# Optimization experiments

Measured on AMD Instinct MI355X. Metric: run time of the kernel, lower is better.

The kernel has to match this reference:

```python
"""Hybrid Fourier / gated-linear-attention diffusion backbone: one inference step.

Trunk of DEPTH interleaved layers. Layer l runs three sub-layers:
  half-step SwiGLU FFN (residual weight 1/2)
  -> token mixer (l mod 2): 0 = FNet-style Fourier mixing over 4 channel groups,
     1 = bidirectional chunked GLA (gated linear attention, low-rank decay gates)
  -> half-step SwiGLU FFN (residual weight 1/2).
Every sub-layer: x + w * gate * RMSNorm_post(f(RMSNorm_pre(x) * (1 + scale) + shift)),
with (shift, scale, gate) per sub-layer from SiLU(cond) @ ada_w[l] + ada_b[l].
Context tokens use cond = c_ctx and see only context; latent tokens use cond = c.
The Fourier mixer treats context and latent as separate sequences; the GLA latent
scans (forward and backward) start from the final context scan state of their direction.
Latent q/k of GLA get axial 2-D rotary positions (row = t // GRID_W, col = t % GRID_W);
context carries no position.

Inputs:
  x_prompt  (BATCH, SEQ, D_MODEL)          context tokens of new requests
  x_sample  (DEC_BATCH, DEC_SEQ, D_MODEL)  noisy latent grid tokens
  state_gla (DEC_BATCH, N_GLA_LAYERS, 2, GLA_HEADS, HEAD_K, HEAD_V) cached final context
            scan states of every GLA layer (axis 2: 0 = forward, 1 = backward direction)
  c         (DEC_BATCH, D_MODEL) conditioning of the latent requests
  c_ctx     (D_MODEL,) learned context modulation vector
  weights (see setup_inputs)
Outputs (tuple):
  y_prompt      (BATCH, SEQ, D_MODEL)
  y_sample      (DEC_BATCH, DEC_SEQ, D_MODEL)
  new_state_gla (BATCH, N_GLA_LAYERS, 2, GLA_HEADS, HEAD_K, HEAD_V)
"""
import jax, jax.numpy as jnp
from jax import lax

D_MODEL = 2048
BATCH = 16
SEQ = 256
DEPTH = 2
DEC_BATCH = 2
DEC_SEQ = 1024

GRID_W = 64
N_MIXERS = 2
N_FOURIER_LAYERS = (DEPTH + 1) // 2
N_GLA_LAYERS = DEPTH // 2
N_MOD = 9
D_FF = 5632
FOURIER_GROUPS = 4
FOURIER_GROUP_W = D_MODEL // FOURIER_GROUPS
GLA_HEADS = 4
DK_TOT = D_MODEL // 2
DV_TOT = D_MODEL
HEAD_K = DK_TOT // GLA_HEADS
HEAD_V = DV_TOT // GLA_HEADS
GATE_RANK = 16
GATE_TAU = 16.0
CHUNK = 64
ROPE_PAIRS = HEAD_K // 4
ROPE_BASE = 10000.0
EPS = 1e-6
GLA_IN_COLS = 4 * DK_TOT + 2 * DV_TOT + 2 * GATE_RANK
GLA_SPLITS = [DK_TOT, 2 * DK_TOT, 3 * DK_TOT, 4 * DK_TOT, 4 * DK_TOT + DV_TOT,
              4 * DK_TOT + 2 * DV_TOT, 4 * DK_TOT + 2 * DV_TOT + GATE_RANK]


def rms_norm(x, g):
    xf = x.astype(jnp.float32)
    y = xf * lax.rsqrt(jnp.mean(xf * xf, axis=-1, keepdims=True) + EPS)
    return (y * g.astype(jnp.float32)).astype(x.dtype)


def modulation(cond, w, b):
    m = jax.nn.silu(cond) @ w + b
    return m.reshape(cond.shape[0], N_MOD, D_MODEL)


def pre_mod(x, g, m, k):
    return rms_norm(x, g) * (1 + m[:, 3 * k + 1, None, :]) + m[:, 3 * k, None, :]


def post_add(x, out, g, m, k, w):
    return x + w * m[:, 3 * k + 2, None, :] * rms_norm(out, g)


def swiglu(h, w_gu, w_down):
    gate, up = jnp.split(h @ w_gu, 2, axis=-1)
    return (jax.nn.silu(gate) * up) @ w_down


def fourier_mix(h, w):
    B, T, _ = h.shape
    hg = h.astype(jnp.float32).reshape(B, T, FOURIER_GROUPS, FOURIER_GROUP_W)
    f = jnp.fft.fft2(hg, axes=(1, 3), norm='ortho').real
    return f.reshape(B, T, D_MODEL).astype(h.dtype) @ w


def axial_rope(rows):
    row = jnp.repeat(jnp.arange(rows), GRID_W).astype(jnp.float32)
    col = jnp.tile(jnp.arange(GRID_W), rows).astype(jnp.float32)
    inv = ROPE_BASE ** (-jnp.arange(ROPE_PAIRS, dtype=jnp.float32) / ROPE_PAIRS)
    ang = jnp.concatenate([row[:, None] * inv, col[:, None] * inv], axis=-1)
    return jnp.cos(ang), jnp.sin(ang)


def apply_rope(x, rope):
    cos, sin = rope
    c = cos[None, :, None, :]
    s = sin[None, :, None, :]
    xr = x.astype(jnp.float32).reshape(x.shape[:-1] + (HEAD_K // 2, 2))
    xe, xo = xr[..., 0], xr[..., 1]
    out = jnp.stack([xe * c - xo * s, xe * s + xo * c], axis=-1)
    return out.reshape(x.shape).astype(x.dtype)


def gla_scan(q, k, v, g, s0):
    B, T, H, _ = q.shape
    n = T // CHUNK

    def chunks(a):
        return a.astype(jnp.float32).reshape(B, n, CHUNK, H, a.shape[-1]).transpose(1, 0, 3, 2, 4)

    causal = jnp.tril(jnp.ones((CHUNK, CHUNK), dtype=bool))[:, :, None]

    def step(S, inp):
        qc, kc, vc, gc = inp
        b = jnp.cumsum(gc, axis=2)
        o_inter = jnp.einsum('bhik,bhkv->bhiv', qc * jnp.exp(b), S)
        diff = b[:, :, :, None, :] - b[:, :, None, :, :]
        decay = jnp.exp(jnp.where(causal, diff, -jnp.inf))
        scores = jnp.einsum('bhik,bhjk,bhijk->bhij', qc, kc, decay)
        o = o_inter + jnp.einsum('bhij,bhjv->bhiv', scores, vc)
        b_last = b[:, :, -1:, :]
        S = jnp.exp(b_last[:, :, 0, :, None]) * S + jnp.einsum(
            'bhjk,bhjv->bhkv', kc * jnp.exp(b_last - b), vc)
        return S, o

    S, o = lax.scan(step, s0.astype(jnp.float32), (chunks(q), chunks(k), chunks(v), chunks(g)))
    o = o.transpose(1, 0, 3, 2, 4).reshape(B, T, H, v.shape[-1])
    return o.astype(v.dtype), S.astype(v.dtype)


def gla_mix(h, w_in, wg_up, b_g, g_norm, w_out, s0, rope):
    B, T, _ = h.shape
    qf, kf, qb, kb, v, r, lr_f, lr_b = jnp.split(h @ w_in, GLA_SPLITS, axis=-1)

    def heads(a):
        return a.reshape(B, T, GLA_HEADS, -1)

    qf, kf, qb, kb, v, r = (heads(a) for a in (qf, kf, qb, kb, v, r))
    if rope is not None:
        qf, kf, qb, kb = (apply_rope(a, rope) for a in (qf, kf, qb, kb))

    def log_decay(lr, d):
        return heads(jax.nn.log_sigmoid((lr @ wg_up[d] + b_g[d]).astype(jnp.float32)) / GATE_TAU)

    scale = HEAD_K ** -0.5
    o_f, s_f = gla_scan(qf * scale, kf, v, log_decay(lr_f, 0), s0[:, 0])

    def flip(a):
        return jnp.flip(a, axis=1)

    o_b, s_b = gla_scan(flip(qb) * scale, flip(kb), flip(v), flip(log_decay(lr_b, 1)), s0[:, 1])
    o = rms_norm(o_f + flip(o_b), g_norm) * jax.nn.silu(r)
    return o.reshape(B, T, DV_TOT) @ w_out, jnp.stack([s_f, s_b], axis=1)


def trunk(x, cond, gla_init, rope, ada_w, ada_b, norm_pre, norm_post, ffn_w_gate_up,
          ffn_w_down, fourier_w, gla_w_in, gla_w_gate_up, gla_b_gate, gla_norm, gla_w_out):
    B = x.shape[0]
    states = []
    for l in range(DEPTH):
        m = modulation(cond, ada_w[l], ada_b[l])
        h = pre_mod(x, norm_pre[l, 0], m, 0)
        x = post_add(x, swiglu(h, ffn_w_gate_up[l, 0], ffn_w_down[l, 0]), norm_post[l, 0], m, 0, 0.5)
        h = pre_mod(x, norm_pre[l, 1], m, 1)
        j = l // N_MIXERS
        if l % N_MIXERS == 0:
            out = fourier_mix(h, fourier_w[j])
        else:
            if gla_init is None:
                s0 = jnp.zeros((B, 2, GLA_HEADS, HEAD_K, HEAD_V), x.dtype)
            else:
                s0 = gla_init[:, j]
            out, st = gla_mix(h, gla_w_in[j], gla_w_gate_up[j], gla_b_gate[j], gla_norm[j],
                              gla_w_out[j], s0, rope)
            states.append(st)
        x = post_add(x, out, norm_post[l, 1], m, 1, 1.0)
        h = pre_mod(x, norm_pre[l, 2], m, 2)
        x = post_add(x, swiglu(h, ffn_w_gate_up[l, 1], ffn_w_down[l, 1]), norm_post[l, 2], m, 2, 0.5)
    return x, states


def setup_inputs(seed: int = 0) -> dict:
    key = jax.random.key(seed)
    ks = jax.random.split(key, 17)
    f32 = jnp.float32
    nrm = lambda k, s, sc: jax.random.normal(k, s, f32) * sc
    return {
        'x_prompt': nrm(ks[0], (BATCH, SEQ, D_MODEL), 1.0),
        'x_sample': nrm(ks[1], (DEC_BATCH, DEC_SEQ, D_MODEL), 1.0),
        'state_gla': nrm(ks[2], (DEC_BATCH, N_GLA_LAYERS, 2, GLA_HEADS, HEAD_K, HEAD_V), 0.5),
        'c': nrm(ks[3], (DEC_BATCH, D_MODEL), 1.0),
        'c_ctx': nrm(ks[4], (D_MODEL,), 1.0),
        'ada_w': nrm(ks[5], (DEPTH, D_MODEL, N_MOD * D_MODEL), 0.5 * D_MODEL ** -0.5),
        'ada_b': nrm(ks[6], (DEPTH, N_MOD * D_MODEL), 0.02),
        'norm_pre': 1.0 + nrm(ks[7], (DEPTH, 3, D_MODEL), 0.02),
        'norm_post': 1.0 + nrm(ks[8], (DEPTH, 3, D_MODEL), 0.02),
        'ffn_w_gate_up': nrm(ks[9], (DEPTH, 2, D_MODEL, 2 * D_FF), D_MODEL ** -0.5),
        'ffn_w_down': nrm(ks[10], (DEPTH, 2, D_FF, D_MODEL), D_FF ** -0.5),
        'fourier_w': nrm(ks[11], (N_FOURIER_LAYERS, D_MODEL, D_MODEL), D_MODEL ** -0.5),
        'gla_w_in': nrm(ks[12], (N_GLA_LAYERS, D_MODEL, GLA_IN_COLS), D_MODEL ** -0.5),
        'gla_w_gate_up': nrm(ks[13], (N_GLA_LAYERS, 2, GATE_RANK, DK_TOT), GATE_RANK ** -0.5),
        'gla_b_gate': nrm(ks[14], (N_GLA_LAYERS, 2, DK_TOT), 0.1),
        'gla_norm': 1.0 + nrm(ks[15], (N_GLA_LAYERS, HEAD_V), 0.02),
        'gla_w_out': nrm(ks[16], (N_GLA_LAYERS, DV_TOT, D_MODEL), DV_TOT ** -0.5),
    }


def reference(x_prompt, x_sample, state_gla, c, c_ctx, ada_w, ada_b, norm_pre, norm_post,
              ffn_w_gate_up, ffn_w_down, fourier_w, gla_w_in, gla_w_gate_up, gla_b_gate,
              gla_norm, gla_w_out):
    y_prompt, ctx_states = trunk(x_prompt, c_ctx[None, :], None, None, ada_w, ada_b, norm_pre,
                                 norm_post, ffn_w_gate_up, ffn_w_down, fourier_w, gla_w_in,
                                 gla_w_gate_up, gla_b_gate, gla_norm, gla_w_out)
    new_state_gla = jnp.stack(ctx_states, axis=1)
    rows = x_sample.shape[1] // GRID_W
    rope = axial_rope(rows)
    y_sample, _ = trunk(x_sample, c, state_gla, rope, ada_w, ada_b, norm_pre, norm_post,
                        ffn_w_gate_up, ffn_w_down, fourier_w, gla_w_in, gla_w_gate_up,
                        gla_b_gate, gla_norm, gla_w_out)
    return (y_prompt, y_sample, new_state_gla)
```

## Files before the change

kernel.hip:

```cpp
#include <hip/hip_runtime.h>
#include <hip/hip_cooperative_groups.h>
#include <cstdio>
#include <cstdint>
namespace cg = cooperative_groups;

#define LAS __attribute__((address_space(3)))
typedef unsigned short bf16_t;
typedef short bf16x8 __attribute__((ext_vector_type(8)));
typedef float f32x4 __attribute__((ext_vector_type(4)));
typedef float f32x2 __attribute__((ext_vector_type(2)));
typedef unsigned u32x4 __attribute__((ext_vector_type(4)));
typedef unsigned u32x2 __attribute__((ext_vector_type(2)));

constexpr int D = 2048, FF = 5632, NCTX = 4096, MROWS = 6144, NMOD = 9 * D;
constexpr int PLD = 6400;
constexpr float EPS = 1e-6f;
constexpr int LDS_BYTES = 157696 + 64, LDS_BARST = 157696;

constexpr size_t MiB = 1u << 20;
constexpr size_t WS_PTRTAB = 32768;
constexpr size_t WS_MOD = 1 * MiB, WS_SQ = 2 * MiB, WS_EL = 3 * MiB, WS_FCT = 4 * MiB, WS_CTC = 5 * MiB, WS_CTL = 6 * MiB;
constexpr size_t WS_LR = 11 * MiB;
constexpr size_t WS_COMB = 12 * MiB;
constexpr size_t WS_W1 = 16 * MiB, WS_W2 = 192 * MiB, WS_FW = 280 * MiB, WS_WO = 288 * MiB, WS_WA = 296 * MiB, WS_WV = 322 * MiB;
// ... 259 lines not shown
#define XB_XSUB(j)  (1280 + 64 * (j))
#define XB_XGEN(j)  (2304 + 64 * (j))
#define XB_TOP      3328
#define XB_TOPGEN   3392
#define XCD_BAR_WORDS 3456
#define XB_SPIN_CAP (1u << 18)
__device__ __forceinline__ unsigned xb_ld(unsigned* p)              { return __hip_atomic_load(p, __ATOMIC_RELAXED, __HIP_MEMORY_SCOPE_AGENT); }
__device__ __forceinline__ unsigned xb_add(unsigned* p, unsigned v) { return __hip_atomic_fetch_add(p, v, __ATOMIC_RELAXED, __HIP_MEMORY_SCOPE_AGENT); }
__device__ __forceinline__ unsigned xb_xcc_id() { return (unsigned)__builtin_amdgcn_s_getreg((3 << 11) | 20) & 0xFu; }
#define XB_SPIN(cond, bar) do { unsigned _sp = 0; while (cond) { __builtin_amdgcn_s_sleep(1); \
    if ((++_sp & 255u) == 0u) { if (xb_ld(&(bar)[XB_TMO])) break; if (_sp > XB_SPIN_CAP) { atomicAdd(&(bar)[XB_TMO], 1u); break; } } } } while (0)
struct XcdBarrier { unsigned* bar; unsigned x; volatile LAS unsigned* st; };
__device__ __forceinline__ XcdBarrier xcd_barrier_post(unsigned* bar, volatile LAS unsigned* st) {
    XcdBarrier b; b.bar = bar; b.x = xb_xcc_id(); b.st = st;
    if (threadIdx.x == 0) (void)xb_add(&bar[XB_XCNT(b.x)], 1u);
    return b;
}
__device__ __forceinline__ void xcd_barrier_complete(unsigned* bar, unsigned x, unsigned& nloc, unsigned& nx) {
    const unsigned G = gridDim.x * gridDim.y * gridDim.z;
    unsigned sum, cnt, mine, sp = 0u;
    for (;;) {
        sum = 0u; cnt = 0u; mine = 0u;
#pragma unroll
        for (unsigned j = 0; j < 16; ++j) { const unsigned c = xb_ld(&bar[XB_XCNT(j)]); sum += c; cnt += (c > 0u) ? 1u : 0u; mine = (j == x) ? c : mine; }
        if (sum == G) break;
        __builtin_amdgcn_s_sleep(1);
        if ((++sp & 255u) == 0u) { if (xb_ld(&bar[XB_TMO])) break; if (sp > XB_SPIN_CAP) { atomicAdd(&bar[XB_TMO], 1u); break; } }
    }
    nloc = mine > 0u ? mine : 1u; nx = cnt > 0u ? cnt : 1u;
}
__device__ __forceinline__ void xcd_barrier(const XcdBarrier& b) {
    asm volatile("s_waitcnt vmcnt(0)" ::: "memory");
    __syncthreads();
    if (threadIdx.x == 0) {
        unsigned* bar = b.bar;
        __builtin_amdgcn_s_waitcnt(0);
        unsigned nloc = b.st[0], nx = b.st[1];
        if (nloc == 0u) { xcd_barrier_complete(bar, b.x, nloc, nx); b.st[0] = nloc; b.st[1] = nx; }
        const unsigned old = xb_add(&bar[XB_XSUB(b.x)], 1u);
        const unsigned gen = old / nloc;
        if (old + 1u == (gen + 1u) * nloc) {
            __builtin_amdgcn_fence(__ATOMIC_RELEASE, "agent");
            asm volatile("s_waitcnt vmcnt(0)" ::: "memory");
            const unsigned og = xb_add(&bar[XB_TOP], 1u);
            const unsigned tg = og / nx;
            if (og + 1u == (tg + 1u) * nx) xb_add(&bar[XB_TOPGEN], 1u);
            else XB_SPIN(xb_ld(&bar[XB_TOPGEN]) == tg, bar);
            __builtin_amdgcn_fence(__ATOMIC_ACQUIRE, "agent");
            xb_add(&bar[XB_XGEN(b.x)], 1u);
            asm volatile("s_waitcnt vmcnt(0)" ::: "memory");
        } else {
            XB_SPIN(xb_ld(&bar[XB_XGEN(b.x)]) == gen, bar);
            __builtin_amdgcn_fence(__ATOMIC_ACQUIRE, "agent");
            asm volatile("s_waitcnt vmcnt(0)" ::: "memory");
        }
    }
    __syncthreads();
}

struct Args { const float* in[17]; float* out; unsigned char* ws; };
struct Frame {
    LAS unsigned char* lds; int tid, lane, wave;
    const float *xp, *xs, *state, *cnd, *cctx, *adaw, *adab, *npre, *npost, *wgu, *wdn, *fw, *gin, *ggu, *gbg, *gnorm, *gout;
    float* out; unsigned char* ws;
};
#define WSP(T, off) ((T*)(F.ws + (off)))

__device__ __forceinline__ void transpose_item(const float* W, int N, bf16_t* WT, int K, int dst_row0, LAS float* scr, int k0, int n0, int lane) {
    float v_[32];
#pragma unroll
    for (int i = 0; i < 32; ++i) { const int kk = 2 * i + (lane >> 5); v_[i] = __builtin_nontemporal_load(W + (size_t)(k0 + kk) * N + n0 + (lane & 31)); }
#pragma unroll
    for (int i = 0; i < 32; ++i) { const int kk = 2 * i + (lane >> 5); scr[kk * 33 + (lane & 31)] = v_[i]; }
    asm volatile("s_waitcnt lgkmcnt(0)" ::: "memory");
    const int c = lane & 7;
#pragma unroll
    for (int j = 0; j < 4; ++j) { const int n = (lane >> 3) + 8 * j; const LAS float* s = scr + (8 * c) * 33 + n;
        u32x4 o; o.x = cvt_pk_bf16(s[0 * 33], s[1 * 33]); o.y = cvt_pk_bf16(s[2 * 33], s[3 * 33]); o.z = cvt_pk_bf16(s[4 * 33], s[5 * 33]); o.w = cvt_pk_bf16(s[6 * 33], s[7 * 33]);
        *(u32x4*)(WT + (size_t)(dst_row0 + n) * K + k0 + 8 * c) = o; }
    asm volatile("s_waitcnt lgkmcnt(0)" ::: "memory");
}


__device__ __forceinline__ void convert_ffn(Frame& F, int f, int part, int nparts) {
    LAS float* scr = (LAS float*)(F.lds + F.wave * 16384);
    const int gw = part * 8 + F.wave, NGW = nparts * 8, lane = F.lane;
    constexpr int I1 = 32 * 352, I2 = 88 * 64;
    for (int it = gw; it < I1 + I2; it += NGW) {
        int r = it;
        if (r < I1) { const int kb = r / 352, nb = r % 352, n0 = nb * 32;
            const int dr = (n0 < FF) ? ((n0 >> 7) * 256 + (n0 & 127)) : ((((n0 - FF) >> 7) * 256) + 128 + ((n0 - FF) & 127));
            transpose_item(F.wgu + (size_t)f * D * 11264, 11264, WSP(bf16_t, WS_W1) + (size_t)f * W1_ELEMS, D, dr, scr, kb * 64, n0, lane); continue; }
        r -= I1;
        { const int kb = r / 64, nb = r % 64; transpose_item(F.wdn + (size_t)f * FF * D, D, WSP(bf16_t, WS_W2) + (size_t)f * W2_ELEMS, FF, nb * 32, scr, kb * 64, nb * 32, lane); }
    }
}
template <int WHAT>
__device__ __forceinline__ void convert_misc(Frame& F, int part, int nparts) {
    LAS float* scr = (LAS float*)(F.lds + F.wave * 16384);
    const int gw = part * 8 + F.wave, NGW = nparts * 8, lane = F.lane;
    constexpr int I3 = 32 * 64, I5 = 32 * 257;
    for (int it = gw; it < 2 * I3 + I5; it += NGW) {
        int r = it;
        if (r < I3) { if (WHAT & 1) { const int kb = r / 64, nb = r % 64; transpose_item(F.fw, D, WSP(bf16_t, WS_FW), D, nb * 32, scr, kb * 64, nb * 32, lane); } continue; }
        r -= I3;
        if (r < I3) { if (WHAT & 2) { const int kb = r / 64, nb = r % 64; transpose_item(F.gout, D, WSP(bf16_t, WS_WO), D, nb * 32, scr, kb * 64, nb * 32, lane); } continue; }
        r -= I3;
        if (WHAT & 4) { const int kb = r / 257, nb = r % 257, n0 = nb * 32;
          if (n0 < 4096) transpose_item(F.gin, 8224, WSP(bf16_t, WS_WA), D, n0, scr, kb * 64, n0, lane);
          else if (n0 < 6144) transpose_item(F.gin, 8224, WSP(bf16_t, WS_WV), D, n0 - 4096, scr, kb * 64, n0, lane);
          else transpose_item(F.gin, 8224, WSP(bf16_t, WS_WA), D, n0 - 2048, scr, kb * 64, n0, lane); }
    }
    const size_t gt = (size_t)part * 512 + F.tid, NT = (size_t)nparts * 512;
    if (WHAT & 4) { u32x4* wz = (u32x4*)(WSP(bf16_t, WS_WA) + (size_t)6176 * D);
        for (size_t e = gt; e < (size_t)224 * D / 8; e += NT) wz[e] = (u32x4){0u, 0u, 0u, 0u}; }
}

__device__ __forceinline__ void prologue(Frame& F) {
    const int tid = F.tid, lane = F.lane, wave = F.wave, G = gridDim.x;
    {
        LAS float* Ss = (LAS float*)F.lds;
        LAS float* Red = (LAS float*)(F.lds + 24576);
        for (int e = tid; e < 3 * D; e += 512) { const int c = e >> 11, k = e & 2047; const float v = (c == 0) ? F.cctx[k] : F.cnd[(c - 1) * D + k]; Ss[e] = v / (1.0f + __expf(-v)); }
        __syncthreads();
        float* MOD = WSP(float, WS_MOD);
        for (int it = blockIdx.x; it < 256; it += G) {
            const int l = it >> 7, col0 = (it & 127) * 144; const bool on = lane < 36;
            const float* Wp = F.adaw + (size_t)l * D * NMOD + (size_t)(wave * 256) * NMOD + col0 + 4 * (on ? lane : 0);
            f32x4 a0 = {0.f, 0.f, 0.f, 0.f}, a1 = a0, a2 = a0;
            if (on) {
                for (int kb = 0; kb < 256; kb += 16) {
                    f32x4 w[16];
#pragma unroll
                    for (int j = 0; j < 16; ++j) w[j] = __builtin_nontemporal_load((const f32x4*)(Wp + (size_t)(kb + j) * NMOD));
#pragma unroll
                    for (int j = 0; j < 16; ++j) { const int k = wave * 256 + kb + j; const float s0 = Ss[k], s1 = Ss[D + k], s2 = Ss[2 * D + k];
                        a0 += w[j] * s0; a1 += w[j] * s1; a2 += w[j] * s2; }
                }
                *(LAS f32x4*)(Red + (wave * 3 + 0) * 144 + 4 * lane) = a0; *(LAS f32x4*)(Red + (wave * 3 + 1) * 144 + 4 * lane) = a1; *(LAS f32x4*)(Red + (wave * 3 + 2) * 144 + 4 * lane) = a2;
            }
            __syncthreads();
            if (tid < 432) { const int c = tid / 144, n = tid % 144; float s = 0.f;
#pragma unroll
                for (int w8 = 0; w8 < 8; ++w8) s += Red[(w8 * 3 + c) * 144 + n];
                MOD[(size_t)(l * 3 + c) * NMOD + col0 + n] = s + F.adab[(size_t)l * NMOD + col0 + n]; }
            __syncthreads();
        }
    }
    convert_ffn(F, 0, blockIdx.x, G);
    {
        const size_t gt = (size_t)blockIdx.x * 512 + tid, NT = (size_t)G * 512;
        for (size_t e = gt; e < (size_t)1024 * 64; e += NT) { const int row = (int)(e >> 6), k0 = (int)(e & 63) * 8, n = row & 511; const bool sn = row >= 512; float v[8];
#pragma unroll
            for (int j = 0; j < 8; ++j) { const int m = (n * (k0 + j)) & 511; float s, c; sincospif((float)m * (1.0f / 256.0f), &s, &c); v[j] = (sn ? s : c) * 0.044194173824159216f; }
            u32x4 o; o.x = cvt_pk_bf16(v[0], v[1]); o.y = cvt_pk_bf16(v[2], v[3]); o.z = cvt_pk_bf16(v[4], v[5]); o.w = cvt_pk_bf16(v[6], v[7]);
            *(u32x4*)(WSP(bf16_t, WS_FCT) + (size_t)row * 512 + k0) = o; }
        for (size_t e = gt; e < (size_t)256 * 64; e += NT) { const int row = (int)(e >> 6), k0 = (int)(e & 63) * 8; float v[8];
#pragma unroll
            for (int j = 0; j < 8; ++j) { const int kk = k0 + j, s_ = kk & 255; const int m = (row * s_) & 255; float s, c; sincospif((float)m * (1.0f / 128.0f), &s, &c); v[j] = (kk >= 256 ? -s : c) * 0.0625f; }
            u32x4 o; o.x = cvt_pk_bf16(v[0], v[1]); o.y = cvt_pk_bf16(v[2], v[3]); o.z = cvt_pk_bf16(v[4], v[5]); o.w = cvt_pk_bf16(v[6], v[7]);
            *(u32x4*)(WSP(bf16_t, WS_CTC) + (size_t)row * 512 + k0) = o; }
        for (size_t e = gt; e < (size_t)1024 * 256; e += NT) { const int row = (int)(e >> 8), k0 = (int)(e & 255) * 8; float v[8];
#pragma unroll
            for (int j = 0; j < 8; ++j) { const int kk = k0 + j, s_ = kk & 1023; const int m = (row * s_) & 1023; float s, c; sincospif((float)m * (1.0f / 512.0f), &s, &c); v[j] = (kk >= 1024 ? -s : c) * 0.03125f; }
            u32x4 o; o.x = cvt_pk_bf16(v[0], v[1]); o.y = cvt_pk_bf16(v[2], v[3]); o.z = cvt_pk_bf16(v[4], v[5]); o.w = cvt_pk_bf16(v[6], v[7]);
            *(u32x4*)(WSP(bf16_t, WS_CTL) + (size_t)row * 2048 + k0) = o; }
    }
}

__device__ __forceinline__ void elem_phase(Frame& F, int s) {
    const int gw = blockIdx.x * 8 + F.wave, NGW = gridDim.x * 8, lane = F.lane;
    const float* MOD = WSP(float, WS_MOD); const float* SQ = WSP(float, WS_SQ); const bf16_t* OUTB = WSP(bf16_t, WS_OUTF); bf16_t* HB = WSP(bf16_t, WS_HB);
    float* COMB = WSP(float, WS_COMB);
    if (s == 0) {
        for (int idx = gw; idx < 54 * 8; idx += NGW) { const int t = idx >> 3, col = (idx & 7) * 256 + 4 * lane, v = t % 3, k = (t / 3) % 3, cc = (t / 9) % 3, l = t / 27;
            const float* m = MOD + (size_t)(l * 3 + cc) * NMOD; f32x4 r;
            if (v == 0) { const float w = (k == 1) ? 1.0f : 0.5f; r = *(const f32x4*)(m + (3 * k + 2) * D + col) * *(const f32x4*)(F.npost + (size_t)(l * 3 + k) * D + col) * w; }
            else if (v == 1) r = *(const f32x4*)(F.npre + (size_t)(l * 3 + k) * D + col) * (*(const f32x4*)(m + (3 * k + 1) * D + col) + 1.0f);
// ... 265 lines not shown
            for (int v2 = 0; v2 < 2; ++v2)
#pragma unroll
                for (int kk = 0; kk < 2; ++kk) va[v2][kk] = *(const LAS bf16x8*)(lds + SC_VS + ((t2 + v2) * 16 + fr) * 144 + kk * 64 + fq * 16);
            __builtin_amdgcn_sched_barrier(0);
#pragma unroll
            for (int v2 = 0; v2 < 2; ++v2) { const int vt = t2 + v2;
#pragma unroll
                for (int kk = 0; kk < 2; ++kk) oa[v2] = __builtin_amdgcn_mfma_f32_16x16x32_bf16(va[v2][kk], pf[kk], oa[v2], 0, 0, 0);
                { u32x2 ob_; ob_.x = cvt_pk_bf16(oa[v2][0], oa[v2][1]); ob_.y = cvt_pk_bf16(oa[v2][2], oa[v2][3]); *(u32x2*)(Op + (size_t)(c * 64 + itile * 16 + fr) * D + vt * 16 + 4 * fq) = ob_; } }
            __builtin_amdgcn_sched_barrier(0);
            bf16x8 kf[2][2], vb[4][2]; f32x4 el4[2];
#pragma unroll
            for (int ct = 0; ct < 2; ++ct) { el4[ct] = *(const LAS f32x4*)(lds + SC_ELS + (w * 32 + ct * 16 + 4 * fq) * 4);
#pragma unroll
                for (int kk = 0; kk < 2; ++kk) kf[ct][kk] = *(const LAS bf16x8*)(lds + SC_KHS + (w * 32 + ct * 16 + fr) * 144 + kk * 64 + fq * 16); }
#pragma unroll
            for (int vt = 0; vt < 4; ++vt)
#pragma unroll
                for (int kk = 0; kk < 2; ++kk) vb[vt][kk] = *(const LAS bf16x8*)(lds + SC_VS + (vt * 16 + fr) * 144 + kk * 64 + fq * 16);
            __builtin_amdgcn_sched_barrier(0);
#pragma unroll
            for (int ct = 0; ct < 2; ++ct)
#pragma unroll
                for (int vt = 0; vt < 4; ++vt) { acc[ct][vt] = acc[ct][vt] * el4[ct];
#pragma unroll
                    for (int kk = 0; kk < 2; ++kk) acc[ct][vt] = __builtin_amdgcn_mfma_f32_16x16x32_bf16(kf[ct][kk], vb[vt][kk], acc[ct][vt], 0, 0, 0); }
#undef SC_LD8
#undef SC_MM8
#undef SC_KEEP8
            SC_WRITE_STS();
            __syncthreads();
        }
        if (!lat) { float* So = F.out + (size_t)MROWS * D + ((size_t)((b * 2 + d) * 4 + h)) * 256 * 512 + vs * 64;
            int sb = (w * 32 + 4 * fq) * 512 + fr; asm volatile("" : "+v"(sb));
#pragma unroll
            for (int ct = 0; ct < 2; ++ct)
#pragma unroll
                for (int vt = 0; vt < 4; ++vt)
#pragma unroll
                    for (int jj = 0; jj < 4; ++jj) So[sb + (ct * 16 + jj) * 512 + vt * 16] = acc[ct][vt][jj]; }
#undef SC_WRITE_STS
#undef SC_LOAD
#undef SC_STORE
    }
}

__device__ __forceinline__ void g4_phase(Frame& F) {
    const int gw = blockIdx.x * 8 + F.wave, NGW = gridDim.x * 8, lane = F.lane;
    const bf16_t* O = WSP(bf16_t, WS_O); const bf16_t* P = WSP(bf16_t, WS_P); bf16_t* ON = WSP(bf16_t, WS_ON);
    for (int r = gw; r < MROWS; r += NGW) {
        const u32x2* o0 = (const u32x2*)(O + (size_t)r * D); const u32x2* o1 = (const u32x2*)(O + ((size_t)MROWS + r) * D);
        const u32x2* rg = (const u32x2*)(P + (size_t)r * PLD + 4096);
        f32x4 o[8]; u32x2 oa_[8], ob_[8], rv_[8]; const f32x4 gn0 = ((const f32x4*)F.gnorm)[lane], gn1 = ((const f32x4*)F.gnorm)[lane + 64];
#pragma unroll
        for (int j = 0; j < 8; ++j) { oa_[j] = o0[lane + 64 * j]; ob_[j] = o1[lane + 64 * j]; rv_[j] = rg[lane + 64 * j]; }
#pragma unroll
        for (int j = 0; j < 8; ++j) { o[j][0] = __uint_as_float(oa_[j].x << 16) + __uint_as_float(ob_[j].x << 16); o[j][1] = __uint_as_float(oa_[j].x & 0xffff0000u) + __uint_as_float(ob_[j].x & 0xffff0000u);
            o[j][2] = __uint_as_float(oa_[j].y << 16) + __uint_as_float(ob_[j].y << 16); o[j][3] = __uint_as_float(oa_[j].y & 0xffff0000u) + __uint_as_float(ob_[j].y & 0xffff0000u); }
        float rr[4];
#pragma unroll
        for (int hh = 0; hh < 4; ++hh) { float s = 0.f;
#pragma unroll
            for (int j = 2 * hh; j < 2 * hh + 2; ++j) s += (o[j][0] * o[j][0] + o[j][1] * o[j][1]) + (o[j][2] * o[j][2] + o[j][3] * o[j][3]);
            rr[hh] = rsqrtf(wave_sum(s) * (1.0f / 512.0f) + EPS); }
        u32x2* on = (u32x2*)(ON + (size_t)r * D);
#pragma unroll
        for (int j = 0; j < 8; ++j) { const f32x4 gn = (j & 1) ? gn1 : gn0; const u32x2 rv = rv_[j];
            const float r0 = __uint_as_float(rv.x << 16), r1 = __uint_as_float(rv.x & 0xffff0000u), r2 = __uint_as_float(rv.y << 16), r3 = __uint_as_float(rv.y & 0xffff0000u);
            const f32x4 v = o[j] * rr[j >> 1] * gn;
            u32x2 w_; w_.x = cvt_pk_bf16(v[0] * silu_f(r0), v[1] * silu_f(r1)); w_.y = cvt_pk_bf16(v[2] * silu_f(r2), v[3] * silu_f(r3)); on[lane + 64 * j] = w_; }
    }
}

enum { K_PRO = 0, K_ELEM, K_SWI, K_F32, K_BF, K_G2, K_SCAN, K_G4 };

template <int kind, int arg>
__device__ __forceinline__ void stage_dispatch(Frame& F, const int G, const int c) {
        if (kind == K_PRO) prologue(F);
        else if (kind == K_ELEM) elem_phase(F, arg);
        else if (kind == K_SWI) {
            pg8::Sched S{}; S.A = (const char*)WSP(bf16_t, WS_HB); S.B = (const char*)(WSP(bf16_t, WS_W1) + (size_t)arg * W1_ELEMS); S.A2 = S.A; S.B2 = S.B; S.sAz = 0; S.sBz = 0;
            S.lda = D; S.ldb = D; S.nM = 24; S.nN = 44; S.nZ = 1; S.nM2 = 0; S.nN2 = 1; S.nwg = 24 * 44; S.G = G; S.c = c; S.bm = 256;
            pg8::EpiSwiGLU<4> E{WSP(bf16_t, WS_HID), 0, 0};
            if (arg == 3 && G == 256) {
                S.nwg = 1024;
                pg8::gemm_phase<pg8::EpiSwiGLU<4>, 4, GP_ALIGN, GP_SP2>(F.lds, F.tid, S, D / 64, E);
                pg8::Sched S2 = S; S2.A = S.A + (size_t)5120 * D * 2; S2.B = S.B + (size_t)36 * 256 * D * 2; S2.A2 = S2.A; S2.B2 = S2.B; S2.nM = 8; S2.nN = 8; S2.nwg = 64; S2.bm = 128;
                pg8::EpiSwiGLU<2> E2{WSP(bf16_t, WS_HID), 5120, 36};
                pg8::gemm_phase<pg8::EpiSwiGLU<2>, 2, false, GP_SP2>(F.lds, F.tid, S2, D / 64, E2);
            } else
            pg8::gemm_phase<pg8::EpiSwiGLU<4>, 4, GP_ALIGN, GP_SP2>(F.lds, F.tid, S, D / 64, E);
            if (arg < 3) { const int first = S.nwg % G; if (c >= first) { convert_ffn(F, arg + 1, c - first, G - first); if (arg == 1) convert_misc<2>(F, c - first, G - first); } }
        } else if (kind == K_F32) {
            pg8::Sched S{}; int nt;
            if (arg < 4) { S.A = (const char*)WSP(bf16_t, WS_HID); S.B = (const char*)(WSP(bf16_t, WS_W2) + (size_t)arg * W2_ELEMS); S.lda = FF; S.ldb = FF; nt = FF / 64; }
            else if (arg == 4) { S.A = (const char*)WSP(bf16_t, WS_FB); S.B = (const char*)WSP(bf16_t, WS_FW); S.lda = D; S.ldb = D; nt = D / 64; }
            else { S.A = (const char*)WSP(bf16_t, WS_ON); S.B = (const char*)WSP(bf16_t, WS_WO); S.lda = D; S.ldb = D; nt = D / 64; }
            S.A2 = S.A; S.B2 = S.B; S.sAz = 0; S.sBz = 0; S.nM = 32; S.nN = 8; S.nZ = 1; S.nM2 = 0; S.nN2 = 1; S.nwg = 256; S.G = G; S.c = c; S.bm = 192;
            pg8::EpiF32Sq E{WSP(bf16_t, WS_OUTF), WSP(float, WS_SQ)};
            pg8::gemm_phase<pg8::EpiF32Sq, 3, false, false>(F.lds, F.tid, S, nt, E);
        } else if (kind == K_BF) {
            pg8::Sched S{}; pg8::EpiBf16 E{}; int nt; E.mode = arg; E.wsb = F.ws; S.G = G; S.c = c; S.nM2 = 0; S.nN2 = 1; S.bm = 256;
            if (arg == pg8::M_GIN) {
                S.A = (const char*)WSP(bf16_t, WS_HB); S.B = (const char*)WSP(bf16_t, WS_WA); S.A2 = (const char*)WSP(bf16_t, WS_WV); S.B2 = (const char*)WSP(bf16_t, WS_HB);
                S.sAz = 0; S.sBz = 0; S.lda = D; S.ldb = D; S.nM = 24; S.nN = 24; S.nZ = 1; S.nM2 = 8; S.nN2 = 24; S.nwg = 576 + 192; nt = D / 64;
                E.d0 = WSP(bf16_t, WS_P); E.d1 = WSP(bf16_t, WS_VT);
            } else if (arg == pg8::M_FA) {
                S.A = (const char*)WSP(bf16_t, WS_FCT); S.B = (const char*)WSP(bf16_t, WS_HB); S.A2 = S.A; S.B2 = S.B; S.sAz = 0; S.sBz = 512 * 2;
                S.lda = 512; S.ldb = D; S.nM = 4; S.nN = 24; S.nZ = 4; S.nwg = 384; nt = 8;
                E.d0 = WSP(bf16_t, WS_YT); E.d1 = WSP(bf16_t, WS_YT) + (size_t)16 * 2048 * 512;
            } else if (arg == pg8::M_FBC) {
                S.A = (const char*)WSP(bf16_t, WS_CTC); S.B = (const char*)WSP(bf16_t, WS_YT); S.A2 = S.A; S.B2 = S.B; S.sAz = 0; S.sBz = (long)2048 * 512 * 2;
                S.lda = 512; S.ldb = 512; S.nM = 1; S.nN = 8; S.nZ = 16; S.nwg = 128; nt = 8;
                E.d0 = WSP(bf16_t, WS_FB); E.d1 = E.d0;
            } else {
                S.A = (const char*)WSP(bf16_t, WS_CTL); S.B = (const char*)(WSP(bf16_t, WS_YT) + (size_t)16 * 2048 * 512); S.A2 = S.A; S.B2 = S.B; S.sAz = 0; S.sBz = (long)2048 * 2048 * 2;
                S.lda = D; S.ldb = D; S.nM = 4; S.nN = 8; S.nZ = 2; S.nwg = 64; nt = 32; S.c = (G == 256) ? ((c + 128) & 255) : c;
                E.d0 = WSP(bf16_t, WS_FB); E.d1 = E.d0;
            }
            pg8::gemm_phase<pg8::EpiBf16, 4, GP_ALIGN, GP_SP2>(F.lds, F.tid, S, nt, E);
            if (arg == pg8::M_FA) { const int first = S.nwg % G; if (first > 0 && c >= first) convert_misc<1>(F, c - first, G - first); else if (first == 0) convert_misc<1>(F, c, G); }
            if (arg == pg8::M_GIN) {
                pg8::Sched S2{}; S2.A = (const char*)WSP(bf16_t, WS_HB); S2.B = (const char*)(WSP(bf16_t, WS_WA) + (size_t)6144 * D); S2.A2 = S2.A; S2.B2 = S2.B; S2.sAz = 512; S2.sBz = 512;
                S2.lda = D; S2.ldb = D; S2.nM = 24; S2.nN = 1; S2.nZ = 8; S2.nM2 = 0; S2.nN2 = 1; S2.nwg = 192; S2.G = G; S2.c = c; S2.bm = 256;
                pg8::EpiLrAtomic E2{WSP(float, WS_LR)};
                pg8::gemm_phase<pg8::EpiLrAtomic, 4, false, GP_SP2>(F.lds, F.tid, S2, 4, E2);
            }
            if (arg == pg8::M_FBL) { if (S.c >= S.nwg) { const int np = G - S.nwg; convert_misc<4>(F, S.c - S.nwg, np > 0 ? np : 1); } else if (G <= S.nwg) convert_misc<4>(F, c, G); }
        } else if (kind == K_G2) g2_phase(F);
        else if (kind == K_SCAN) scan_phase(F);
        else g4_phase(F);
}

#define LDP(i) ((const float*)(w_ + ldoff(tab, (i))))
#define STAGE_SETUP() \
        { int t_ = threadIdx.x; asm volatile("" : "+v"(t_)); F.tid = t_; F.lane = t_ & 63; F.wave = __builtin_amdgcn_readfirstlane(t_ >> 6); \
          size_t z_ = 0; asm volatile("" : "+s"(z_)); unsigned char* w_ = args.ws + z_; F.ws = w_; \
          const long long* tab = (const long long*)(w_ + WS_PTRTAB); \
          F.xp = LDP(0); F.xs = LDP(1); F.state = LDP(2); F.cnd = LDP(3); F.cctx = LDP(4); F.adaw = LDP(5); F.adab = LDP(6); F.npre = LDP(7); F.npost = LDP(8); \
          F.wgu = LDP(9); F.wdn = LDP(10); F.fw = LDP(11); F.gin = LDP(12); F.ggu = LDP(13); F.gbg = LDP(14); F.gnorm = LDP(15); F.gout = LDP(16); F.out = (float*)LDP(17); \
        }
__global__ void __launch_bounds__(512, 2) fwd_megakernel(Args args) {
    extern __shared__ __attribute__((aligned(16))) unsigned char lds_raw[];
    cg::grid_group grid = cg::this_grid();
    Frame F;
    F.lds = (LAS unsigned char*)lds_raw;
    const int G = gridDim.x, c = blockIdx.x;
    if (threadIdx.x < 16) ((LAS unsigned*)(F.lds + LDS_BARST))[threadIdx.x] = 0u;
    if (threadIdx.x == 0) { long long* tab = (long long*)(args.ws + WS_PTRTAB); const char* wb = (const char*)args.ws;
#pragma unroll
        for (int i = 0; i < 17; ++i) tab[i] = (long long)((const char*)args.in[i] - wb);
        tab[17] = (long long)((const char*)args.out - wb);
        __threadfence(); }
    __syncthreads();
    const XcdBarrier xbar = xcd_barrier_post((unsigned*)args.ws, (volatile LAS unsigned*)(F.lds + LDS_BARST));
#define RUN_STAGE(KIND, ARG, SYNC) do { constexpr int kind = (KIND), arg = (ARG); \
        STAGE_SETUP(); \
        stage_dispatch<kind, arg>(F, G, c); \
        if (SYNC) { if ((SYNC) == 2 && args.ws == nullptr) grid.sync(); xcd_barrier(xbar); } } while (0)
#define RUN_F32E(ARG, S, SLOT) do { \
        STAGE_SETUP(); \
        stage_dispatch<K_F32, (ARG)>(F, G, c); \
        if (G == 256) { pg8::Sched S_{}; S_.nM = 32; S_.nN = 8; S_.nZ = 1; S_.nM2 = 0; S_.nN2 = 1; S_.nwg = 256; S_.G = G; S_.c = c; S_.bm = 192; S_.lda = D; S_.ldb = D; S_.A = (const char*)F.ws; S_.B = S_.A; S_.A2 = S_.A; S_.B2 = S_.A; \
            pg8::Unit u_; (void)S_.next(0, u_); fused_elem(F, (S), (SLOT), u_.pm, u_.pn); } \
        else { xcd_barrier(xbar); STAGE_SETUP(); elem_phase(F, (S)); } \
        if ((S) < 6) xcd_barrier(xbar); } while (0)
    RUN_STAGE(K_PRO, 0, 2);
    RUN_STAGE(K_ELEM, 0, 1); RUN_STAGE(K_SWI, 0, 1); RUN_F32E(0, 1, 0);
    RUN_STAGE(K_BF, pg8::M_FA, 1); RUN_STAGE(K_BF, pg8::M_FBC, 0); RUN_STAGE(K_BF, pg8::M_FBL, 1); RUN_F32E(4, 2, 1);
    RUN_STAGE(K_SWI, 1, 1); RUN_F32E(1, 3, 2);
    RUN_STAGE(K_SWI, 2, 1); RUN_F32E(2, 4, 3);
    RUN_STAGE(K_BF, pg8::M_GIN, 1); RUN_STAGE(K_G2, 0, 1); RUN_STAGE(K_SCAN, 0, 1); RUN_STAGE(K_G4, 0, 1); RUN_F32E(5, 5, 4);
    RUN_STAGE(K_SWI, 3, 1); RUN_F32E(3, 6, 5);
#undef RUN_F32E
#undef RUN_STAGE
// ... 23 lines not shown
```

Baseline: 2.334 ms.

## Double-buffer FFN weight transpose loads and apply split SwiGLU schedule to all FFNs

```diff
diff --git a/kernel.hip b/kernel.hip
--- a/kernel.hip
+++ b/kernel.hip
@@ -365,18 +365,47 @@
 }
 
 
+struct TItem { const float* W; bf16_t* WT; int N, K, dr, k0, n0; };
+__device__ __forceinline__ void ti_load(const TItem& t, int lane, float (&v)[32]) {
+#pragma unroll
+    for (int i = 0; i < 32; ++i) { const int kk = 2 * i + (lane >> 5); v[i] = __builtin_nontemporal_load(t.W + (size_t)(t.k0 + kk) * t.N + t.n0 + (lane & 31)); }
+}
+__device__ __forceinline__ void ti_store(const TItem& t, LAS float* scr, int lane, const float (&v)[32]) {
+#pragma unroll
+    for (int i = 0; i < 32; ++i) { const int kk = 2 * i + (lane >> 5); scr[kk * 33 + (lane & 31)] = v[i]; }
+    asm volatile("s_waitcnt lgkmcnt(0)" ::: "memory");
+    const int c = lane & 7;
+#pragma unroll
+    for (int j = 0; j < 4; ++j) { const int n = (lane >> 3) + 8 * j; const LAS float* s = scr + (8 * c) * 33 + n;
+        u32x4 o; o.x = cvt_pk_bf16(s[0 * 33], s[1 * 33]); o.y = cvt_pk_bf16(s[2 * 33], s[3 * 33]); o.z = cvt_pk_bf16(s[4 * 33], s[5 * 33]); o.w = cvt_pk_bf16(s[6 * 33], s[7 * 33]);
+        *(u32x4*)(t.WT + (size_t)(t.dr + n) * t.K + t.k0 + 8 * c) = o; }
+    asm volatile("s_waitcnt lgkmcnt(0)" ::: "memory");
+}
 __device__ __forceinline__ void convert_ffn(Frame& F, int f, int part, int nparts) {
     LAS float* scr = (LAS float*)(F.lds + F.wave * 16384);
     const int gw = part * 8 + F.wave, NGW = nparts * 8, lane = F.lane;
-    constexpr int I1 = 32 * 352, I2 = 88 * 64;
-    for (int it = gw; it < I1 + I2; it += NGW) {
-        int r = it;
-        if (r < I1) { const int kb = r / 352, nb = r % 352, n0 = nb * 32;
-            const int dr = (n0 < FF) ? ((n0 >> 7) * 256 + (n0 & 127)) : ((((n0 - FF) >> 7) * 256) + 128 + ((n0 - FF) & 127));
-            transpose_item(F.wgu + (size_t)f * D * 11264, 11264, WSP(bf16_t, WS_W1) + (size_t)f * W1_ELEMS, D, dr, scr, kb * 64, n0, lane); continue; }
-        r -= I1;
-        { const int kb = r / 64, nb = r % 64; transpose_item(F.wdn + (size_t)f * FF * D, D, WSP(bf16_t, WS_W2) + (size_t)f * W2_ELEMS, FF, nb * 32, scr, kb * 64, nb * 32, lane); }
-    }
+    constexpr int I1 = 32 * 352, I2 = 88 * 64, NIT = I1 + I2;
+    const float* w1 = F.wgu + (size_t)f * D * 11264; bf16_t* w1t = WSP(bf16_t, WS_W1) + (size_t)f * W1_ELEMS;
+    const float* w2 = F.wdn + (size_t)f * FF * D; bf16_t* w2t = WSP(bf16_t, WS_W2) + (size_t)f * W2_ELEMS;
+#define FFN_DECODE(it_, T) do { int r_ = (it_); \
+        if (r_ < I1) { const int kb = r_ / 352, nb = r_ % 352, n0 = nb * 32; T.W = w1; T.WT = w1t; T.N = 11264; T.K = D; T.k0 = kb * 64; T.n0 = n0; \
+            T.dr = (n0 < FF) ? ((n0 >> 7) * 256 + (n0 & 127)) : ((((n0 - FF) >> 7) * 256) + 128 + ((n0 - FF) & 127)); } \
+        else { r_ -= I1; const int kb = r_ / 64, nb = r_ % 64; T.W = w2; T.WT = w2t; T.N = D; T.K = FF; T.k0 = kb * 64; T.n0 = nb * 32; T.dr = nb * 32; } } while (0)
+    int it = gw; if (it >= NIT) return;
+    TItem ta, tb; float va[32], vb[32];
+    FFN_DECODE(it, ta); ti_load(ta, lane, va);
+    for (;;) {
+        int nx = it + NGW; bool has = nx < NIT;
+        if (has) { FFN_DECODE(nx, tb); ti_load(tb, lane, vb); }
+        ti_store(ta, scr, lane, va);
+        if (!has) break;
+        it = nx; nx = it + NGW; has = nx < NIT;
+        if (has) { FFN_DECODE(nx, ta); ti_load(ta, lane, va); }
+        ti_store(tb, scr, lane, vb);
+        if (!has) break;
+        it = nx;
+    }
+#undef FFN_DECODE
 }
 template <int WHAT>
 __device__ __forceinline__ void convert_misc(Frame& F, int part, int nparts) {
@@ -808,7 +837,7 @@
             pg8::Sched S{}; S.A = (const char*)WSP(bf16_t, WS_HB); S.B = (const char*)(WSP(bf16_t, WS_W1) + (size_t)arg * W1_ELEMS); S.A2 = S.A; S.B2 = S.B; S.sAz = 0; S.sBz = 0;
             S.lda = D; S.ldb = D; S.nM = 24; S.nN = 44; S.nZ = 1; S.nM2 = 0; S.nN2 = 1; S.nwg = 24 * 44; S.G = G; S.c = c; S.bm = 256;
             pg8::EpiSwiGLU<4> E{WSP(bf16_t, WS_HID), 0, 0};
-            if (arg == 3 && G == 256) {
+            if (G == 256) {
                 S.nwg = 1024;
                 pg8::gemm_phase<pg8::EpiSwiGLU<4>, 4, GP_ALIGN, GP_SP2>(F.lds, F.tid, S, D / 64, E);
                 pg8::Sched S2 = S; S2.A = S.A + (size_t)5120 * D * 2; S2.B = S.B + (size_t)36 * 256 * D * 2; S2.A2 = S2.A; S2.B2 = S2.B; S2.nM = 8; S2.nN = 8; S2.nwg = 64; S2.bm = 128;
@@ -816,7 +845,7 @@
                 pg8::gemm_phase<pg8::EpiSwiGLU<2>, 2, false, GP_SP2>(F.lds, F.tid, S2, D / 64, E2);
             } else
             pg8::gemm_phase<pg8::EpiSwiGLU<4>, 4, GP_ALIGN, GP_SP2>(F.lds, F.tid, S, D / 64, E);
-            if (arg < 3) { const int first = S.nwg % G; if (c >= first) { convert_ffn(F, arg + 1, c - first, G - first); if (arg == 1) convert_misc<2>(F, c - first, G - first); } }
+            if (arg < 3) { const int first = (G == 256) ? 64 : S.nwg % G; if (c >= first) { convert_ffn(F, arg + 1, c - first, G - first); if (arg == 1) convert_misc<2>(F, c - first, G - first); } }
         } else if (kind == K_F32) {
             pg8::Sched S{}; int nt;
             if (arg < 4) { S.A = (const char*)WSP(bf16_t, WS_HID); S.B = (const char*)(WSP(bf16_t, WS_W2) + (size_t)arg * W2_ELEMS); S.lda = FF; S.ldb = FF; nt = FF / 64; }
```

After: 2.328 ms. No clear change (-0.2%).
